# Optimization experiments

Measured on AMD Instinct MI355X. Metric: run time of the kernel, lower is better.

Reference implementation:

```python
"""Hybrid post-norm (DeepNorm) decoder layer with parallel head groups.

One layer = one mixer sub-layer. A single combined input projection of the
shared normalised stream feeds two parallel head groups:
  A) causal Conformer convolution module (GLU -> depthwise conv width 31 ->
     channel LayerNorm -> swish), Mamba-style SiLU-gated;
  B) chunked causal spatial-gating MLP (gMLP SGU, chunks of 128 positions,
     per-head masked lower-triangular 128x128 W_s), Mamba-style SiLU-gated.
Group outputs are concatenated and passed through one output projection; the
residual update is x <- LayerNorm(alpha*x + mix). A per-layer input embedding
p[i] is then projected to D_MODEL, gated by sigmoid of the stream and added.

Inputs:  x (BATCH, SEQ, D_MODEL), p (DEPTH, BATCH, SEQ, 256), weights stacked
         over DEPTH.
Output:  (BATCH, SEQ, D_MODEL)
"""
import jax, jax.numpy as jnp
from jax import lax

D_MODEL = 1024
BATCH = 2
SEQ = 8192
DEPTH = 1

D_PLE = 256
D_MIX = D_MODEL
D_CONV = D_MIX // 2
D_SGU = D_MIX - D_CONV
CONV_WIDTH = 31
N_SGU_HEADS = 8
SGU_HEAD_DIM = D_SGU // N_SGU_HEADS
CHUNK = 128
LN_EPS = 1e-5
ALPHA = (2 * DEPTH) ** 0.25
BETA = (8 * DEPTH) ** -0.25
D_IN = 3 * D_CONV + 3 * D_SGU


def _layer_norm(x, g, b):
    xf = x.astype(jnp.float32)
    mu = jnp.mean(xf, axis=-1, keepdims=True)
    var = jnp.mean(jnp.square(xf - mu), axis=-1, keepdims=True)
    y = (xf - mu) * lax.rsqrt(var + LN_EPS)
    return (y * g.astype(jnp.float32) + b.astype(jnp.float32)).astype(x.dtype)


def _causal_depthwise_conv(a, w, b):
    out = lax.conv_general_dilated(
        a, w[:, None, :].astype(a.dtype),
        window_strides=(1,),
        padding=[(CONV_WIDTH - 1, 0)],
        dimension_numbers=("NWC", "WIO", "NWC"),
        feature_group_count=a.shape[-1])
    return out + b


def _conformer_conv_branch(a_val, a_gate, a_z, conv_w, conv_b, ln_g, ln_b):
    a = a_val * jax.nn.sigmoid(a_gate)
    a = _causal_depthwise_conv(a, conv_w, conv_b)
    a = jax.nn.silu(_layer_norm(a, ln_g, ln_b))
    return a * jax.nn.silu(a_z)


def _chunked_sgu_branch(b_u, b_v, b_z, ln_g, ln_b, w_s, b_s):
    bsz, seq, _ = b_u.shape
    u = jax.nn.gelu(b_u, approximate=False)
    v = _layer_norm(jax.nn.gelu(b_v, approximate=False), ln_g, ln_b)
    vh = v.reshape(bsz, seq // CHUNK, CHUNK, N_SGU_HEADS, SGU_HEAD_DIM)
    mask = jnp.tril(jnp.ones((CHUNK, CHUNK), dtype=bool))
    w = jnp.where(mask[None], w_s, jnp.zeros((), w_s.dtype))
    sv = jnp.einsum("hts,bcshd->bcthd", w, vh)
    sv = sv + jnp.transpose(b_s)[None, None, :, :, None]
    sv = sv.reshape(bsz, seq, D_SGU)
    return (u * sv) * jax.nn.silu(b_z)


def setup_inputs(seed: int = 0) -> dict:
    key = jax.random.key(seed)
    ks = jax.random.split(key, 20)
    f32 = jnp.float32
    nrm = lambda k, shape, s: jax.random.normal(k, shape, f32) * s
    return {
        "x": nrm(ks[0], (BATCH, SEQ, D_MODEL), 1.0),
        "p": nrm(ks[1], (DEPTH, BATCH, SEQ, D_PLE), 1.0),
        "ln_emb_g": 1.0 + nrm(ks[2], (D_MODEL,), 0.02),
        "ln_emb_b": nrm(ks[3], (D_MODEL,), 0.02),
        "w_in": nrm(ks[4], (DEPTH, D_MODEL, D_IN), D_MODEL ** -0.5),
        "conv_w": nrm(ks[5], (DEPTH, CONV_WIDTH, D_CONV), CONV_WIDTH ** -0.5),
        "conv_b": nrm(ks[6], (DEPTH, D_CONV), 0.02),
        "conv_ln_g": 1.0 + nrm(ks[7], (DEPTH, D_CONV), 0.02),
        "conv_ln_b": nrm(ks[8], (DEPTH, D_CONV), 0.02),
        "sgu_ln_g": 1.0 + nrm(ks[9], (DEPTH, D_SGU), 0.02),
        "sgu_ln_b": nrm(ks[10], (DEPTH, D_SGU), 0.02),
        "w_s": nrm(ks[11], (DEPTH, N_SGU_HEADS, CHUNK, CHUNK), CHUNK ** -0.5),
        "b_s": 1.0 + nrm(ks[12], (DEPTH, N_SGU_HEADS, CHUNK), 0.02),
        "w_out": nrm(ks[13], (DEPTH, D_MIX, D_MODEL), BETA * D_MIX ** -0.5),
        "post_ln_g": 1.0 + nrm(ks[14], (DEPTH, D_MODEL), 0.02),
        "post_ln_b": nrm(ks[15], (DEPTH, D_MODEL), 0.02),
        "w_ple": nrm(ks[16], (DEPTH, D_PLE, D_MODEL), D_PLE ** -0.5),
        "w_ple_gate": nrm(ks[17], (DEPTH, D_MODEL, D_MODEL), D_MODEL ** -0.5),
        "b_ple_gate": nrm(ks[18], (DEPTH, D_MODEL), 0.02),
    }


def reference(x, p, ln_emb_g, ln_emb_b, w_in, conv_w, conv_b, conv_ln_g, conv_ln_b,
              sgu_ln_g, sgu_ln_b, w_s, b_s, w_out, post_ln_g, post_ln_b,
              w_ple, w_ple_gate, b_ple_gate):
    splits = [D_CONV, 2 * D_CONV, 3 * D_CONV, 3 * D_CONV + D_SGU, 3 * D_CONV + 2 * D_SGU]
    h = _layer_norm(x, ln_emb_g, ln_emb_b)
    for i in range(DEPTH):
        proj = jnp.einsum("bsd,de->bse", h, w_in[i])
        a_val, a_gate, a_z, b_u, b_v, b_z = jnp.split(proj, splits, axis=-1)
        y_a = _conformer_conv_branch(a_val, a_gate, a_z, conv_w[i], conv_b[i],
                                     conv_ln_g[i], conv_ln_b[i])
        y_b = _chunked_sgu_branch(b_u, b_v, b_z, sgu_ln_g[i], sgu_ln_b[i], w_s[i], b_s[i])
        y = jnp.concatenate([y_a, y_b], axis=-1)
        mix = jnp.einsum("bse,ed->bsd", y, w_out[i])
        h = _layer_norm(ALPHA * h + mix, post_ln_g[i], post_ln_b[i])
        pe = jnp.einsum("bsk,kd->bsd", p[i], w_ple[i])
        gate = jax.nn.sigmoid(jnp.einsum("bsd,de->bse", h, w_ple_gate[i]) + b_ple_gate[i])
        h = h + gate * pe
    return h
```

## Files before the change

kernel.hip:

```cpp
#include <hip/hip_runtime.h>
#include <hip/hip_cooperative_groups.h>
#include <cstdio>
#include <cstdint>
namespace cg = cooperative_groups;
namespace pg8 {
#define PG8_LAS __attribute__((address_space(3)))
typedef unsigned short bf16_t;
typedef short bf16x8 __attribute__((ext_vector_type(8)));
typedef float f32x4 __attribute__((ext_vector_type(4)));
typedef unsigned u32x4 __attribute__((ext_vector_type(4)));
constexpr int BM = 256, BK = 64, HALF = 128, HTB = HALF * BK * 2  , STAGE_BYTES = 8 * HTB, NXCD = 8, WGM = 8;

__host__ __device__ __forceinline__ int lds_byte(int r, int c) { const int st = (r >> 4) * 2 + (c >> 5), rr = r & 15, cc = c & 31, ob = rr * 64 + cc * 2; return st * 1024 + (ob ^ (((ob >> 9) & 1) << 5)); }
__host__ __device__ __forceinline__ void stage_rc(int b, int& R, int& C) { const int st = b / 1024, sb = b % 1024, swz = sb ^ (((sb >> 9) & 1) << 5); R = (st >> 1) * 16 + swz / 64; C = (st & 1) * 32 + (swz % 64) / 2; }
__host__ __device__ __forceinline__ int perm32(int rho) { const int n = rho >> 4, i = rho & 15; return 8 * (i >> 2) + 4 * n + (i & 3); }

struct Unit { int pm, pn; };
struct Gemm { const bf16_t* A; const bf16_t* Bt; int M, N, K; };

struct StaticOrder {
    int nM, nN, nwg, G, c;
    __host__ __device__ void init(int M, int N, int G_, int c_) { nM = M / BM; nN = N / BM; nwg = nM * nN; G = G_; c = c_; }
    __host__ __device__ bool next(int i, Unit& u) const {
        const long L = (long)i * G + c; if (L >= nwg) return false;
// ... 30 lines not shown
#pragma unroll
            for (int n = 0; n < 2; ++n) bv[bj][n] = bias ? *(const f32x4*)(bias + bcol0 + bj * HALF + 4 * n) : (f32x4){0.f, 0.f, 0.f, 0.f};
#pragma unroll
        for (int ai = 0; ai < 2; ++ai)
#pragma unroll
            for (int m = 0; m < 4; ++m) { bf16_t* rowp = base + (size_t)(row0 + ai * HALF + m * 16) * ldc + col0;
#pragma unroll
                for (int bj = 0; bj < 2; ++bj) { f32x4 v0 = acc[ai][bj][m][0] + bv[bj][0], v1 = acc[ai][bj][m][1] + bv[bj][1];
                    if (ACT == 1) { f32x2 a = gelu_pk((f32x2){v0[0], v0[1]}), b = gelu_pk((f32x2){v0[2], v0[3]}), c = gelu_pk((f32x2){v1[0], v1[1]}), d = gelu_pk((f32x2){v1[2], v1[3]});
                        v0 = (f32x4){a.x, a.y, b.x, b.y}; v1 = (f32x4){c.x, c.y, d.x, d.y}; }
                    v0 = v0 * sc; v1 = v1 * sc; u32x4 w; w.x = cvt_pk_bf16(v0[0], v0[1]); w.y = cvt_pk_bf16(v0[2], v0[3]); w.z = cvt_pk_bf16(v1[0], v1[1]); w.w = cvt_pk_bf16(v1[2], v1[3]);
                    *(u32x4*)(rowp + bj * HALF) = w; } }
    }
};
__device__ __forceinline__ float sigm(float x) { return __builtin_amdgcn_rcpf(1.0f + __builtin_amdgcn_exp2f(-1.44269504089f * x)); }
__device__ __forceinline__ f32x4 sigm4(f32x4 v) { return (f32x4){sigm(v[0]), sigm(v[1]), sigm(v[2]), sigm(v[3])}; }
__device__ __forceinline__ f32x4 gelu4(f32x4 v) { const f32x2 a = gelu_pk((f32x2){v[0], v[1]}), b = gelu_pk((f32x2){v[2], v[3]}); return (f32x4){a.x, a.y, b.x, b.y}; }
__device__ __forceinline__ u32x4 pack8(f32x4 v0, f32x4 v1) { u32x4 w; w.x = cvt_pk_bf16(v0[0], v0[1]); w.y = cvt_pk_bf16(v0[2], v0[3]); w.z = cvt_pk_bf16(v1[0], v1[1]); w.w = cvt_pk_bf16(v1[2], v1[3]); return w; }
__device__ __forceinline__ f32x4 unpk_lo(u32x4 w) { return (f32x4){__uint_as_float(w.x << 16), __uint_as_float(w.x & 0xffff0000u), __uint_as_float(w.y << 16), __uint_as_float(w.y & 0xffff0000u)}; }
__device__ __forceinline__ f32x4 unpk_hi(u32x4 w) { return (f32x4){__uint_as_float(w.z << 16), __uint_as_float(w.z & 0xffff0000u), __uint_as_float(w.w << 16), __uint_as_float(w.w & 0xffff0000u)}; }

struct EpiP1 {
    static constexpr bool PERM = true, AFTER_DRAIN = false;
    bf16_t *Ab, *SZ, *UG, *GV;
    __device__ __forceinline__ void operator()(const f32x4 (&acc)[2][2][4][2], const Unit& u, int wr, int wc, int fr, int fq) const {
        const int row0 = u.pm * BM + wr * 64 + fr, pn = u.pn, cl = wc * 32 + 8 * fq;
        if (pn < 4 || (pn >= 6 && pn < 10)) {
            const bool glu = pn < 4; bf16_t* base = glu ? Ab : UG; const int colt = 128 * (glu ? pn : pn - 6) + cl;
#pragma unroll
            for (int ai = 0; ai < 2; ++ai)
#pragma unroll
                for (int m = 0; m < 4; ++m) { bf16_t* rowp = base + (size_t)(row0 + ai * HALF + m * 16) * 512 + colt;
                    const f32x4 v0 = acc[ai][0][m][0], v1 = acc[ai][0][m][1], g0 = acc[ai][1][m][0], g1 = acc[ai][1][m][1];
                    f32x4 o0, o1;
                    if (glu) { o0 = v0 * sigm4(g0); o1 = v1 * sigm4(g1); }
                    else { o0 = gelu4(v0) * (g0 * sigm4(g0)); o1 = gelu4(v1) * (g1 * sigm4(g1)); }
                    *(u32x4*)rowp = pack8(o0, o1); }
        } else {
            const bool sil = pn < 6; bf16_t* base = sil ? SZ : GV; const int colt = 256 * (sil ? pn - 4 : pn - 10) + cl;
#pragma unroll
            for (int ai = 0; ai < 2; ++ai)
#pragma unroll
                for (int m = 0; m < 4; ++m) { bf16_t* rowp = base + (size_t)(row0 + ai * HALF + m * 16) * 512 + colt;
#pragma unroll
                    for (int bj = 0; bj < 2; ++bj) { const f32x4 v0 = acc[ai][bj][m][0], v1 = acc[ai][bj][m][1]; f32x4 o0, o1;
                        if (sil) { o0 = v0 * sigm4(v0); o1 = v1 * sigm4(v1); } else { o0 = gelu4(v0); o1 = gelu4(v1); }
                        *(u32x4*)(rowp + bj * HALF) = pack8(o0, o1); } }
        }
    }
};

struct EpiP3 {
    static constexpr bool PERM = true, AFTER_DRAIN = true;
    const bf16_t* H; float* R; bf16_t* RB; float* statsP; float alpha;
    __device__ __forceinline__ void fused(f32x4 (&acc)[2][2][4][2], const Unit& u, int wr, int wc, int fr, int fq, PG8_LAS unsigned char* lds, int wid, int lane) const {
        PG8_LAS f32x2* P = (PG8_LAS f32x2*)lds;
        const int col0 = u.pn * BM + wc * 32 + 8 * fq;
#pragma unroll
        for (int ai = 0; ai < 2; ++ai)
#pragma unroll
            for (int m = 0; m < 4; ++m) { const int r = ai * HALF + wr * 64 + m * 16 + fr; const size_t off = (size_t)(u.pm * BM + r) * 1024 + col0; float s1 = 0.f, s2 = 0.f;
#pragma unroll
                for (int bj = 0; bj < 2; ++bj) { const u32x4 hh = *(const u32x4*)(H + off + bj * HALF);
                    const f32x4 v0 = acc[ai][bj][m][0] + alpha * unpk_lo(hh), v1 = acc[ai][bj][m][1] + alpha * unpk_hi(hh);
                    *(f32x4*)(R + off + bj * HALF) = v0; *(f32x4*)(R + off + bj * HALF + 4) = v1; *(u32x4*)(RB + off + bj * HALF) = pack8(v0, v1);
                    s1 += (v0[0] + v0[1]) + (v0[2] + v0[3]) + (v1[0] + v1[1]) + (v1[2] + v1[3]);
                    s2 += (v0[0] * v0[0] + v0[1] * v0[1]) + (v0[2] * v0[2] + v0[3] * v0[3]) + (v1[0] * v1[0] + v1[1] * v1[1]) + (v1[2] * v1[2] + v1[3] * v1[3]); }
                s1 += __shfl_xor(s1, 16); s1 += __shfl_xor(s1, 32); s2 += __shfl_xor(s2, 16); s2 += __shfl_xor(s2, 32);
                if (fq == 0) P[r * 4 + wc] = (f32x2){s1, s2}; }
        __syncthreads();
        const int tid = wid * 64 + lane;
        if (tid < 256) { const f32x2 a = P[tid * 4 + 0], b = P[tid * 4 + 1], c = P[tid * 4 + 2], d = P[tid * 4 + 3];
            *(f32x2*)(statsP + (size_t)(u.pm * BM + tid) * 8 + u.pn * 2) = (f32x2){(a.x + b.x) + (c.x + d.x), (a.y + b.y) + (c.y + d.y)}; }
    }
};

struct EpiP4 {
    static constexpr bool PERM = true, AFTER_DRAIN = true;
    const float* R; const bf16_t* PE; const float* statsP; const float* cp1; const float* cp2; const float* bgate; const float* g; const float* b; float* out; float eps;
    __device__ __forceinline__ void fused(f32x4 (&acc)[2][2][4][2], const Unit& u, int wr, int wc, int fr, int fq, PG8_LAS unsigned char* lds, int wid, int lane) const {
        PG8_LAS float* C = (PG8_LAS float*)lds;
        PG8_LAS f32x2* T = (PG8_LAS f32x2*)(lds + 2048);
        const int tid = wid * 64 + lane;
        { const int col = tid & 255, which = tid >> 8; const float* cp = cp1 + which * (16 * 1024); float s = 0.f;
#pragma unroll
          for (int kb = 0; kb < 16; ++kb) s += cp[kb * 1024 + u.pn * BM + col];
          if (which) s += bgate[u.pn * BM + col];
          C[which * 256 + col] = s; }
        if (tid < 256) { const float* sp = statsP + (size_t)(u.pm * BM + tid) * 8; const f32x4 a = *(const f32x4*)sp, bq = *(const f32x4*)(sp + 4);
            const float s1 = (a[0] + a[2]) + (bq[0] + bq[2]), s2 = (a[1] + a[3]) + (bq[1] + bq[3]);
            const float mu = s1 * (1.0f / 1024.0f); float var = s2 * (1.0f / 1024.0f) - mu * mu; var = var < 0.f ? 0.f : var;
            T[tid] = (f32x2){mu, 1.0f / sqrtf(var + eps)}; }
        __syncthreads();
#pragma unroll
        for (int bj = 0; bj < 2; ++bj) {
            const int cl = wc * 32 + 8 * fq + bj * HALF, gc = u.pn * BM + cl;
            const f32x4 c1a = *(const PG8_LAS f32x4*)(C + cl), c1b = *(const PG8_LAS f32x4*)(C + cl + 4), c2a = *(const PG8_LAS f32x4*)(C + 256 + cl), c2b = *(const PG8_LAS f32x4*)(C + 256 + cl + 4);
            const f32x4 ga = *(const f32x4*)(g + gc), gb = *(const f32x4*)(g + gc + 4), ba = *(const f32x4*)(b + gc), bb = *(const f32x4*)(b + gc + 4);
#pragma unroll
            for (int ai = 0; ai < 2; ++ai)
#pragma unroll
                for (int m = 0; m < 4; ++m) { const int r = ai * HALF + wr * 64 + m * 16 + fr; const f32x2 sr = T[r]; const size_t off = (size_t)(u.pm * BM + r) * 1024 + gc;
                    const f32x4 r0 = *(const f32x4*)(R + off), r1 = *(const f32x4*)(R + off + 4); const u32x4 pw = *(const u32x4*)(PE + off);
                    const f32x4 p0 = unpk_lo(pw), p1 = unpk_hi(pw);
                    const f32x4 gp0 = (acc[ai][bj][m][0] - sr.x * c1a) * sr.y + c2a, gp1 = (acc[ai][bj][m][1] - sr.x * c1b) * sr.y + c2b;
                    const f32x4 h0 = (r0 - sr.x) * sr.y * ga + ba, h1 = (r1 - sr.x) * sr.y * gb + bb;
                    *(f32x4*)(out + off) = h0 + sigm4(gp0) * p0; *(f32x4*)(out + off + 4) = h1 + sigm4(gp1) * p1; }
        }
    }
};

template <class Epi, class Sched, bool ALIGN_EPI = false, bool SP2 = false>
__device__ __forceinline__ void gemm_phase(PG8_LAS unsigned char* lds, const Gemm g, const Sched& S, const Epi& E) {
    int tid_ = threadIdx.x; asm volatile("" : "+v"(tid_));
    const int tid = tid_, wid = __builtin_amdgcn_readfirstlane(tid >> 6), lane = tid & 63, wr = wid >> 2, wc = wid & 3, fr = lane & 15, fq = lane >> 4;
    const int K = g.K, nt = K / BK;
    unsigned voffA[2], voffB[2];
#pragma unroll
    for (int i = 0; i < 2; ++i) { int R, C; stage_rc(tid * 16 + i * 8192, R, C); const int Rb = Epi::PERM ? ((R & ~31) + perm32(R & 31)) : R;
        voffA[i] = (unsigned)(R * K + C) * 2u; voffB[i] = (unsigned)(Rb * K + C) * 2u; }
    const size_t kstep = (size_t)(BK * 2);
    const size_t hstep = (size_t)HALF * K * 2;
    const size_t tstep = 2 * hstep;
    const unsigned ldsw = (unsigned)wid * 1024u;
    const int aoff = lds_byte(wr * 64 + fr, fq * 8), boff = lds_byte(wc * 32 + fr, fq * 8);
#define PG8_SA(b, h) (((b) * 2 + (h)) * HTB)
#define PG8_SB(b, h) ((4 + (b) * 2 + (h)) * HTB)
#define PG8_STAGE(bufoff, gbase, voff) do { _Pragma("unroll") for (int _i = 0; _i < 2; ++_i) \
        __builtin_amdgcn_global_load_lds((const unsigned*)((const char*)(gbase) + (voff)[_i]), (PG8_LAS unsigned*)(lds + (bufoff) + ldsw + _i * 8192), 16, 0, 0); } while (0)
#define PG8_LDA(dst, b, h) do { _Pragma("unroll") for (int m = 0; m < 4; ++m) _Pragma("unroll") for (int k = 0; k < 2; ++k) dst[m][k] = *(const PG8_LAS bf16x8*)(lds + PG8_SA(b, h) + aoff + m * 2048 + k * 1024); } while (0)
#define PG8_LDB(dst, b, h) do { _Pragma("unroll") for (int n = 0; n < 2; ++n) _Pragma("unroll") for (int k = 0; k < 2; ++k) dst[n][k] = *(const PG8_LAS bf16x8*)(lds + PG8_SB(b, h) + boff + n * 2048 + k * 1024); } while (0)
#define PG8_MMA(ai, bj, At, Bt) do { __builtin_amdgcn_s_setprio(1); _Pragma("unroll") for (int m = 0; m < 4; ++m) _Pragma("unroll") for (int n = 0; n < 2; ++n) _Pragma("unroll") for (int k = 0; k < 2; ++k) \
        acc[ai][bj][m][n] = __builtin_amdgcn_mfma_f32_16x16x32_bf16(Bt[n][k], At[m][k], acc[ai][bj][m][n], 0, 0, 0); __builtin_amdgcn_s_setprio(0); } while (0)
#define PG8_WAIT_V(n) asm volatile("s_waitcnt vmcnt(" #n ")" ::: "memory")
#define PG8_WAIT_L(n) asm volatile("s_waitcnt lgkmcnt(" #n ")" ::: "memory")
#define PG8_BAR __builtin_amdgcn_s_barrier()
#define PG8_SCHED __builtin_amdgcn_sched_barrier(0)
    Unit cur, nxt; int ui = 0;
    if (!S.next(0, cur)) return;
    f32x4 acc[2][2][4][2];
#pragma unroll
    for (int a = 0; a < 2; ++a)
#pragma unroll
        for (int b = 0; b < 2; ++b)
#pragma unroll
            for (int m = 0; m < 4; ++m)
#pragma unroll
                for (int n = 0; n < 2; ++n) acc[a][b][m][n] = (f32x4){0.f, 0.f, 0.f, 0.f};
    bf16x8 At[4][2], B0[2][2], B1[2][2];
    const char* cA = (const char*)g.A + (size_t)cur.pm * tstep; const char* cB = (const char*)g.Bt + (size_t)cur.pn * tstep;
    S.a_ready(cur);
    if constexpr (SP2) {
        PG8_STAGE(PG8_SB(0, 0), cB, voffB); PG8_STAGE(PG8_SB(0, 1), cB + hstep, voffB); PG8_STAGE(PG8_SA(0, 0), cA, voffA); PG8_STAGE(PG8_SA(0, 1), cA + hstep, voffA);
        if (wr == 1) PG8_BAR;
        PG8_WAIT_V(2); PG8_BAR;
        PG8_STAGE(PG8_SB(1, 0), cB + kstep, voffB); PG8_STAGE(PG8_SA(1, 0), cA + kstep, voffA); PG8_STAGE(PG8_SB(1, 1), cB + hstep + kstep, voffB);
// ... 22 lines not shown
            PG8_LDB(B0, 1, 0); PG8_LDB(B1, 1, 1); PG8_SCHED; PG8_LDA(At, 1, 0); PG8_STAGE(PG8_SA(0, 1), a2 + hstep, voffA);
            PG8_WAIT_V(8); PG8_WAIT_L(0); PG8_BAR; PG8_MMA(0, 0, At, B0); PG8_MMA(0, 1, At, B1); PG8_BAR; PG8_SCHED;
            PG8_LDA(At, 1, 1); PG8_STAGE(PG8_SB(1, 0), b3, voffB); PG8_STAGE(PG8_SB(1, 1), b3 + hstep, voffB); PG8_STAGE(PG8_SA(1, 0), a3, voffA);
            PG8_WAIT_V(8); PG8_WAIT_L(0); PG8_BAR; PG8_MMA(1, 0, At, B0); PG8_MMA(1, 1, At, B1); PG8_BAR; PG8_SCHED;
            } else {
            PG8_LDB(B0, 0, 0); PG8_SCHED; PG8_LDA(At, 0, 0); PG8_STAGE(PG8_SA(1, 1), a1 + hstep, voffA);
            PG8_WAIT_L(8); PG8_BAR; PG8_WAIT_L(0); PG8_MMA(0, 0, At, B0); PG8_BAR; PG8_SCHED;
            PG8_LDB(B1, 0, 1); PG8_STAGE(PG8_SB(0, 0), b2, voffB);
            PG8_BAR; PG8_WAIT_L(0); PG8_MMA(0, 1, At, B1); PG8_BAR;
            PG8_LDA(At, 0, 1); PG8_STAGE(PG8_SA(0, 0), a2, voffA);
            PG8_BAR; PG8_WAIT_L(0); PG8_MMA(1, 0, At, B0); PG8_BAR; PG8_SCHED;
            PG8_STAGE(PG8_SB(0, 1), b2 + hstep, voffB);
            PG8_WAIT_V(6); PG8_BAR; PG8_MMA(1, 1, At, B1); PG8_BAR;
            PG8_LDB(B0, 1, 0); PG8_SCHED; PG8_LDA(At, 1, 0); PG8_STAGE(PG8_SA(0, 1), a2 + hstep, voffA);
            PG8_WAIT_L(8); PG8_BAR; PG8_WAIT_L(0); PG8_MMA(0, 0, At, B0); PG8_BAR; PG8_SCHED;
            PG8_LDB(B1, 1, 1); PG8_STAGE(PG8_SB(1, 0), b3, voffB);
            PG8_BAR; PG8_WAIT_L(0); PG8_MMA(0, 1, At, B1); PG8_BAR;
            PG8_LDA(At, 1, 1); PG8_STAGE(PG8_SA(1, 0), a3, voffA);
            PG8_BAR; PG8_WAIT_L(0); PG8_MMA(1, 0, At, B0); PG8_BAR; PG8_SCHED;
            PG8_STAGE(PG8_SB(1, 1), b3 + hstep, voffB);
            PG8_WAIT_V(6); PG8_BAR; PG8_MMA(1, 1, At, B1); PG8_BAR;
            }
        }
        if constexpr (ALIGN_EPI) { if (wr == 0) PG8_BAR; }
        if constexpr (!Epi::AFTER_DRAIN) { E(acc, cur, wr, wc, fr, fq); S.done(cur); }
        if (!has_next) break;
#pragma unroll
        for (int a = 0; a < 2; ++a)
#pragma unroll
            for (int b = 0; b < 2; ++b)
#pragma unroll
                for (int m = 0; m < 4; ++m)
#pragma unroll
                    for (int n = 0; n < 2; ++n) acc[a][b][m][n] = (f32x4){0.f, 0.f, 0.f, 0.f};
        cur = nxt; cA = nA; cB = nB; ++ui;
        if constexpr (ALIGN_EPI) { if (wr == 1) PG8_BAR; }
    }
    PG8_WAIT_V(0);
    if constexpr (!ALIGN_EPI) { if (wr == 0) PG8_BAR; }
    PG8_BAR;
    if constexpr (Epi::AFTER_DRAIN) { E.fused(acc, cur, wr, wc, fr, fq, lds, wid, lane); S.done(cur); }
#undef PG8_SA
#undef PG8_SB
#undef PG8_STAGE
#undef PG8_LDA
#undef PG8_LDB
#undef PG8_MMA
#undef PG8_WAIT_V
#undef PG8_WAIT_L
#undef PG8_BAR
#undef PG8_SCHED
}
}
#ifndef REP_P0
#define REP_P0 1
#endif
#ifndef REP_P1
#define REP_P1 1
#endif
#ifndef REP_P2
#define REP_P2 1
#endif
#ifndef REP_P3
#define REP_P3 1
#endif
#ifndef REP_P4
#define REP_P4 1
#endif
#ifndef PG8_SP2
#define PG8_SP2 true
#endif
#ifndef PG8_ALIGN
#define PG8_ALIGN true
#endif
#define LAS __attribute__((address_space(3)))
typedef unsigned short bf16;
typedef unsigned v4u __attribute__((ext_vector_type(4)));
typedef unsigned v2u __attribute__((ext_vector_type(2)));
typedef float f32x4 __attribute__((ext_vector_type(4)));
typedef float f32x2 __attribute__((ext_vector_type(2)));
typedef short bf16x8 __attribute__((ext_vector_type(8)));
#define LDS_WAIT() asm volatile("s_waitcnt lgkmcnt(0)" ::: "memory")

constexpr int NWAVES = 8, NTHR = 512;
constexpr int M = 16384, D = 1024, DIN = 3072, DPLE = 256, DC = 512, SEQ = 8192, CHUNK = 128, NHEAD = 8, CW = 31;
constexpr float LN_EPS = 1e-5f, ALPHA = 1.189207115002721f;
constexpr size_t MiB = 1u << 20;
constexpr size_t WS_CP1 = 0, WS_CP2 = 64 * 1024, WS_STATSP = 128 * 1024;
constexpr size_t WS_WSB = 1 * MiB;
constexpr size_t WS_WIN = 2 * MiB, WS_WOUT = 8 * MiB, WS_WG = 10 * MiB, WS_WPLE = 12 * MiB;
constexpr size_t WS_H = 16 * MiB, WS_PB = 48 * MiB, WS_PE = 56 * MiB, WS_Y = 88 * MiB, WS_RB = 120 * MiB;
constexpr size_t WS_AB = 152 * MiB, WS_SZ = 168 * MiB, WS_UG = 184 * MiB, WS_GV = 200 * MiB;
constexpr size_t WS_R = 152 * MiB;
constexpr size_t WS_END = 216 * MiB;
constexpr int LDS_BYTES = 147456;

__device__ __forceinline__ unsigned f2bf(float f) { unsigned u = __builtin_bit_cast(unsigned, f); return (u + 0x7fffu + ((u >> 16) & 1u)) >> 16; }
__device__ __forceinline__ unsigned pk2(float lo, float hi) { return f2bf(lo) | (f2bf(hi) << 16); }
__device__ __forceinline__ float bf_lo(unsigned u) { return __uint_as_float(u << 16); }
__device__ __forceinline__ float bf_hi(unsigned u) { return __uint_as_float(u & 0xffff0000u); }
__device__ __forceinline__ float wave_sum(float v) {
#pragma unroll
    for (int o = 1; o < 64; o <<= 1) v += __shfl_xor(v, o);
    return v;
}
__device__ __forceinline__ float sigm_f(float x) { return __builtin_amdgcn_rcpf(1.0f + __builtin_amdgcn_exp2f(-1.44269504089f * x)); }
// ... 32 lines not shown
    for (;;) {
        sum = 0u; cnt = 0u; mine = 0u;
#pragma unroll
        for (unsigned j = 0; j < 16; ++j) { const unsigned c = xb_ld(&bar[XB_XCNT(j)]); sum += c; cnt += (c > 0u) ? 1u : 0u; mine = (j == x) ? c : mine; }
        if (sum == G) break;
        __builtin_amdgcn_s_sleep(1);
        if ((++sp & 255u) == 0u) { if (xb_ld(&bar[XB_TMO])) break; if (sp > XB_SPIN_CAP) { atomicAdd(&bar[XB_TMO], 1u); break; } }
    }
    nloc = mine > 0u ? mine : 1u; nx = cnt > 0u ? cnt : 1u;
}

__device__ __forceinline__ void xcd_barrier(const XcdBarrier& b) {
    asm volatile("s_waitcnt vmcnt(0)" ::: "memory");
    __syncthreads();
    if (threadIdx.x == 0) {
        unsigned* bar = b.bar;
        __builtin_amdgcn_s_waitcnt(0);
        unsigned nloc = b.st[0], nx = b.st[1];
        if (nloc == 0u) { xcd_barrier_complete(bar, b.x, nloc, nx); b.st[0] = nloc; b.st[1] = nx; }
        const unsigned old = xb_add(&bar[XB_XSUB(b.x)], 1u);
        const unsigned gen = old / nloc;
        if (old + 1u == (gen + 1u) * nloc) {
            __builtin_amdgcn_fence(__ATOMIC_RELEASE, "agent");
            asm volatile("s_waitcnt vmcnt(0)" ::: "memory");
            const unsigned og = xb_add(&bar[XB_TOP], 1u);
            const unsigned tg = og / nx;
            if (og + 1u == (tg + 1u) * nx) xb_add(&bar[XB_TOPGEN], 1u);
            else XB_SPIN(xb_ld(&bar[XB_TOPGEN]) == tg, bar);
            __builtin_amdgcn_fence(__ATOMIC_ACQUIRE, "agent");
            xb_add(&bar[XB_XGEN(b.x)], 1u);
            asm volatile("s_waitcnt vmcnt(0)" ::: "memory");
        } else {
            XB_SPIN(xb_ld(&bar[XB_XGEN(b.x)]) == gen, bar);
            __builtin_amdgcn_fence(__ATOMIC_ACQUIRE, "agent");
            asm volatile("s_waitcnt vmcnt(0)" ::: "memory");
        }
    }
    __syncthreads();
}

struct Args { const float* in[19]; float* out; unsigned char* ws; };

__device__ __forceinline__ int win_map(int n) {
    const int seg = n >> 9, o = n & 511, blk = o >> 7, w = o & 127;
    if (seg == 0) return 256 * blk + w;
    if (seg == 1) return 256 * blk + 128 + w;
    if (seg == 2) return 1024 + o;
    if (seg == 3) return 1536 + 256 * blk + w;
    if (seg == 5) return 1536 + 256 * blk + 128 + w;
    return 2560 + o;
}
template <bool GATE>
__device__ __forceinline__ void tr_item(const float* W, int K, int N, bf16* WT, int drow, LAS float* scr, int k0, int n0, int lane, const float* g, const float* b, float* cp1, float* cp2) {
#pragma unroll 8
    for (int i = 0; i < 32; ++i) { const int kk = 2 * i + (lane >> 5); scr[kk * 33 + (lane & 31)] = W[(size_t)(k0 + kk) * N + n0 + (lane & 31)]; }
    LDS_WAIT(); asm volatile("" ::: "memory");
    const int c = lane & 7;
    float gs[8];
#pragma unroll
    for (int e = 0; e < 8; ++e) gs[e] = GATE ? g[k0 + 8 * c + e] : 1.0f;
#pragma unroll
    for (int j = 0; j < 4; ++j) { const int n = (lane >> 3) + 8 * j; const LAS float* s = scr + (8 * c) * 33 + n;
        v4u o; o.x = pk2(s[0 * 33] * gs[0], s[1 * 33] * gs[1]); o.y = pk2(s[2 * 33] * gs[2], s[3 * 33] * gs[3]); o.z = pk2(s[4 * 33] * gs[4], s[5 * 33] * gs[5]); o.w = pk2(s[6 * 33] * gs[6], s[7 * 33] * gs[7]);
        *(v4u*)(WT + (size_t)(drow + n) * K + k0 + 8 * c) = o; }
    if (GATE) { const int n = lane & 31, half = lane >> 5; float s1 = 0.f, s2 = 0.f;
#pragma unroll 8
        for (int kk = 0; kk < 32; ++kk) { const int k = 32 * half + kk; const float w = scr[k * 33 + n]; s1 += g[k0 + k] * w; s2 += b[k0 + k] * w; }
        s1 += __shfl_xor(s1, 32); s2 += __shfl_xor(s2, 32);
        if (lane < 32) { cp1[(k0 >> 6) * N + n0 + n] = s1; cp2[(k0 >> 6) * N + n0 + n] = s2; } }
    LDS_WAIT(); asm volatile("" ::: "memory");
}

__device__ __forceinline__ void p0_prologue(const Args& a, LAS unsigned char* lds, int wave, int lane) {
    unsigned char* ws = a.ws;
    LAS float* scr = (LAS float*)(lds + wave * 16384);
    const int gw = blockIdx.x * NWAVES + wave, NGW = gridDim.x * NWAVES;
    constexpr int I_IN = (D / 64) * (DIN / 32), I_OUT = (D / 64) * (D / 32), I_G = I_OUT, I_PLE = (DPLE / 64) * (D / 32);
    constexpr int NITEMS = I_IN + I_OUT + I_G + I_PLE;
    for (int it = gw; it < NITEMS; it += NGW) {
        int r = it;
        if (r < I_IN) { const int nblk = DIN / 32, kb = r / nblk, nb = r % nblk; tr_item<false>(a.in[4], D, DIN, (bf16*)(ws + WS_WIN), win_map(32 * nb), scr, 64 * kb, 32 * nb, lane, nullptr, nullptr, nullptr, nullptr); continue; } r -= I_IN;
        if (r < I_OUT) { const int nblk = D / 32, kb = r / nblk, nb = r % nblk; tr_item<false>(a.in[13], D, D, (bf16*)(ws + WS_WOUT), 32 * nb, scr, 64 * kb, 32 * nb, lane, nullptr, nullptr, nullptr, nullptr); continue; } r -= I_OUT;
        if (r < I_G) { const int nblk = D / 32, kb = r / nblk, nb = r % nblk; tr_item<true>(a.in[17], D, D, (bf16*)(ws + WS_WG), 32 * nb, scr, 64 * kb, 32 * nb, lane, a.in[14], a.in[15], (float*)(ws + WS_CP1), (float*)(ws + WS_CP2)); continue; } r -= I_G;
        { const int nblk = D / 32, kb = r / nblk, nb = r % nblk; tr_item<false>(a.in[16], DPLE, D, (bf16*)(ws + WS_WPLE), 32 * nb, scr, 64 * kb, 32 * nb, lane, nullptr, nullptr, nullptr, nullptr); }
    }
    {
        const float* x = a.in[0]; bf16* H = (bf16*)(ws + WS_H);
        f32x4 gg[4], bb[4];
#pragma unroll
        for (int j = 0; j < 4; ++j) { gg[j] = *(const f32x4*)(a.in[2] + 4 * lane + 256 * j); bb[j] = *(const f32x4*)(a.in[3] + 4 * lane + 256 * j); }
        for (int m = gw; m < M; m += NGW) {
            const f32x4* xr = (const f32x4*)(x + (size_t)m * D) + lane;
            f32x4 v[4]; float s = 0.f;
#pragma unroll
            for (int j = 0; j < 4; ++j) { v[j] = xr[64 * j]; s += (v[j][0] + v[j][1]) + (v[j][2] + v[j][3]); }
            const float mean = wave_sum(s) * (1.f / D); float s2 = 0.f;
#pragma unroll
            for (int j = 0; j < 4; ++j) { v[j] = v[j] - mean; s2 += (v[j][0] * v[j][0] + v[j][1] * v[j][1]) + (v[j][2] * v[j][2] + v[j][3] * v[j][3]); }
            const float rstd = 1.f / sqrtf(wave_sum(s2) * (1.f / D) + LN_EPS);
            v2u* o8 = (v2u*)(H + (size_t)m * D) + lane;
#pragma unroll
            for (int j = 0; j < 4; ++j) { const f32x4 y = v[j] * rstd * gg[j] + bb[j]; o8[64 * j] = (v2u){pk2(y[0], y[1]), pk2(y[2], y[3])}; }
        }
    }
    {
        const float* p = a.in[1]; bf16* Pb = (bf16*)(ws + WS_PB);
        const int gt = blockIdx.x * NTHR + threadIdx.x, NGT = gridDim.x * NTHR;
        for (int i = gt; i < M * DPLE / 8; i += NGT) { const f32x4 a0 = *(const f32x4*)(p + (size_t)i * 8), a1 = *(const f32x4*)(p + (size_t)i * 8 + 4);
            *(v4u*)(Pb + (size_t)i * 8) = (v4u){pk2(a0[0], a0[1]), pk2(a0[2], a0[3]), pk2(a1[0], a1[1]), pk2(a1[2], a1[3])}; }
        const float* wsrc = a.in[11]; bf16* Wsb = (bf16*)(ws + WS_WSB);
        for (int i = gt; i < NHEAD * CHUNK * CHUNK / 8; i += NGT) { const int t = (i >> 4) & 127, s0 = (i & 15) * 8;
            const f32x4 a0 = *(const f32x4*)(wsrc + (size_t)i * 8), a1 = *(const f32x4*)(wsrc + (size_t)i * 8 + 4);
            float e[8] = {a0[0], a0[1], a0[2], a0[3], a1[0], a1[1], a1[2], a1[3]};
#pragma unroll
            for (int k = 0; k < 8; ++k) e[k] = (s0 + k <= t) ? e[k] : 0.f;
            *(v4u*)(Wsb + (size_t)i * 8) = (v4u){pk2(e[0], e[1]), pk2(e[2], e[3]), pk2(e[4], e[5]), pk2(e[6], e[7])}; }
    }
}

template <int J> struct ConvStep {
    static __device__ __forceinline__ void run(f32x2 (&acc)[16], const f32x2 (&w)[CW], const LAS unsigned char* p) {
        const unsigned d = *(const LAS unsigned*)(p + J * 1024); const f32x2 v = (f32x2){bf_lo(d), bf_hi(d)};
#pragma unroll
        for (int k = 0; k < CW; ++k) { const int t = J - k; if (t >= 0 && t < 16) acc[t] += w[k] * v; }
        ConvStep<J + 1>::run(acc, w, p);
    }
};
template <> struct ConvStep<46> { static __device__ __forceinline__ void run(f32x2 (&)[16], const f32x2 (&)[CW], const LAS unsigned char*) {} };
__device__ __forceinline__ void conv_item(LAS unsigned char* lds, int it, const bf16* Ab, const bf16* SZ, bf16* Y, const f32x2 (&w)[CW], f32x2 cb,
                                          const float* lng, const float* lnb, int tid, int wave, int lane) {
    const int m0 = it * 32, t0 = m0 & (SEQ - 1);
    LAS unsigned char* in = lds; LAS float* outt = (LAS float*)(lds + 65536);
    {
        v4u v[8];
#pragma unroll
        for (int i = 0; i < 8; ++i) { const int q = tid + i * NTHR, row = q >> 6, c16 = q & 63; v[i] = (v4u){0u, 0u, 0u, 0u};
            if (q < 62 * 64 && t0 - 30 + row >= 0) v[i] = *(const v4u*)(Ab + (size_t)(m0 - 30 + row) * DC + c16 * 8); }
#pragma unroll
        for (int i = 0; i < 8; ++i) { const int q = tid + i * NTHR, row = q >> 6, c16 = q & 63; if (q < 62 * 64) *(LAS v4u*)(in + row * 1024 + c16 * 16) = v[i]; }
    }
    __syncthreads();
    const int cp = tid & 255, rh = tid >> 8;
    f32x2 acc[16];
#pragma unroll
    for (int t = 0; t < 16; ++t) acc[t] = (f32x2){0.f, 0.f};
    ConvStep<0>::run(acc, w, in + (16 * rh) * 1024 + cp * 4);
#pragma unroll
    for (int t = 0; t < 16; ++t) *(LAS f32x2*)(outt + (16 * rh + t) * DC + 2 * cp) = acc[t] + cb;
    __syncthreads();
    {
        f32x4 gg[2], bb[2]; v2u zz[4][2];
#pragma unroll
        for (int j = 0; j < 2; ++j) { const int c = 4 * lane + 256 * j; gg[j] = *(const f32x4*)(lng + c); bb[j] = *(const f32x4*)(lnb + c);
#pragma unroll
            for (int rr = 0; rr < 4; ++rr) zz[rr][j] = *(const v2u*)(SZ + (size_t)(m0 + 4 * wave + rr) * DC + c); }
#pragma unroll
        for (int rr = 0; rr < 4; ++rr) { const int row = 4 * wave + rr; const size_t m = (size_t)(m0 + row);
            f32x4 v[2]; float s = 0.f;
#pragma unroll
            for (int j = 0; j < 2; ++j) { v[j] = *(const LAS f32x4*)(outt + row * DC + 4 * lane + 256 * j); s += (v[j][0] + v[j][1]) + (v[j][2] + v[j][3]); }
            const float mean = wave_sum(s) * (1.f / DC); float s2 = 0.f;
#pragma unroll
            for (int j = 0; j < 2; ++j) { v[j] = v[j] - mean; s2 += (v[j][0] * v[j][0] + v[j][1] * v[j][1]) + (v[j][2] * v[j][2] + v[j][3] * v[j][3]); }
            const float rstd = 1.f / sqrtf(wave_sum(s2) * (1.f / DC) + LN_EPS);
#pragma unroll
            for (int j = 0; j < 2; ++j) { const int c = 4 * lane + 256 * j;
                f32x4 y = v[j] * rstd * gg[j] + bb[j];
                y = (f32x4){y[0] * sigm_f(y[0]), y[1] * sigm_f(y[1]), y[2] * sigm_f(y[2]), y[3] * sigm_f(y[3])};
                y = y * (f32x4){bf_lo(zz[rr][j].x), bf_hi(zz[rr][j].x), bf_lo(zz[rr][j].y), bf_hi(zz[rr][j].y)};
                *(v2u*)(Y + m * D + c) = (v2u){pk2(y[0], y[1]), pk2(y[2], y[3])}; } }
    }
    __syncthreads();
}

__device__ __forceinline__ void sgu_item(LAS unsigned char* lds, int it, const bf16* GV, const bf16* UG, const bf16* Wsb, const float* bs, const float* lng, const float* lnb, bf16* Y,
                                         int tid, int wave, int lane) {
    constexpr int RS = 516;
    const int c = it >> 1, hh = it & 1, m0 = c * CHUNK;
    {
        const f32x4 g0 = *(const f32x4*)(lng + 8 * lane), g1 = *(const f32x4*)(lng + 8 * lane + 4), b0 = *(const f32x4*)(lnb + 8 * lane), b1 = *(const f32x4*)(lnb + 8 * lane + 4);
        v4u raw[16];
#pragma unroll
        for (int i = 0; i < 16; ++i) raw[i] = *(const v4u*)(GV + (size_t)(m0 + 16 * wave + i) * DC + 8 * lane);
#pragma unroll
        for (int i = 0; i < 16; ++i) {
            f32x4 x0 = (f32x4){bf_lo(raw[i].x), bf_hi(raw[i].x), bf_lo(raw[i].y), bf_hi(raw[i].y)}, x1 = (f32x4){bf_lo(raw[i].z), bf_hi(raw[i].z), bf_lo(raw[i].w), bf_hi(raw[i].w)};
            const float s = (x0[0] + x0[1]) + (x0[2] + x0[3]) + (x1[0] + x1[1]) + (x1[2] + x1[3]);
            const float mean = wave_sum(s) * (1.f / DC);
            x0 = x0 - mean; x1 = x1 - mean;
            const float q = (x0[0] * x0[0] + x0[1] * x0[1]) + (x0[2] * x0[2] + x0[3] * x0[3]) + (x1[0] * x1[0] + x1[1] * x1[1]) + (x1[2] * x1[2] + x1[3] * x1[3]);
            const float rstd = 1.f / sqrtf(wave_sum(q) * (1.f / DC) + LN_EPS);
            x0 = x0 * rstd * g0 + b0; x1 = x1 * rstd * g1 + b1;
            if ((lane >> 5) == hh) { LAS unsigned* dst = (LAS unsigned*)(lds + (16 * wave + i) * RS + (lane & 31) * 16);
                dst[0] = pk2(x0[0], x0[1]); dst[1] = pk2(x0[2], x0[3]); dst[2] = pk2(x1[0], x1[1]); dst[3] = pk2(x1[2], x1[3]); }
        }
    }
    __syncthreads();
    {
        const int hl = wave >> 1, dh = wave & 1, h = 4 * hh + hl, dbase = hl * 64 + dh * 32, fr = lane & 15, q = lane >> 4;
        bf16x8 vf[2][4];
#pragma unroll
        for (int nb = 0; nb < 2; ++nb)
#pragma unroll
            for (int ks = 0; ks < 4; ++ks)
#pragma unroll
                for (int jj = 0; jj < 8; ++jj) vf[nb][ks][jj] = (short)*(const LAS unsigned short*)(lds + (32 * ks + 8 * q + jj) * RS + 2 * (dbase + 16 * nb + fr));
        f32x4 acc[8][2];
#pragma unroll
        for (int tb = 0; tb < 8; ++tb) { acc[tb][0] = (f32x4){0.f, 0.f, 0.f, 0.f}; acc[tb][1] = (f32x4){0.f, 0.f, 0.f, 0.f}; }
#pragma unroll
        for (int tb = 0; tb < 8; ++tb)
#pragma unroll
            for (int ks = 0; ks < 4; ++ks) if (ks <= (tb >> 1)) {
                const bf16x8 wf = *(const bf16x8*)(Wsb + ((size_t)(h * CHUNK + 16 * tb + fr)) * CHUNK + 32 * ks + 8 * q);
                acc[tb][0] = __builtin_amdgcn_mfma_f32_16x16x32_bf16(vf[0][ks], wf, acc[tb][0], 0, 0, 0);
                acc[tb][1] = __builtin_amdgcn_mfma_f32_16x16x32_bf16(vf[1][ks], wf, acc[tb][1], 0, 0, 0); }
#pragma unroll
        for (int tb = 0; tb < 8; ++tb) { const int t = 16 * tb + fr; const float bias = bs[h * CHUNK + t]; const size_t m = (size_t)(m0 + t);
#pragma unroll
            for (int nb = 0; nb < 2; ++nb) { const int col = 256 * hh + dbase + 16 * nb + 4 * q;
                const v2u ug = *(const v2u*)(UG + m * DC + col);
                const f32x4 o = (acc[tb][nb] + bias) * (f32x4){bf_lo(ug.x), bf_hi(ug.x), bf_lo(ug.y), bf_hi(ug.y)};
                *(v2u*)(Y + m * D + DC + col) = (v2u){pk2(o[0], o[1]), pk2(o[2], o[3])}; } }
    }
    __syncthreads();
}

__device__ __forceinline__ void p2_mixer(const Args& a, LAS unsigned char* lds, int tid, int wave, int lane) {
    unsigned char* ws = a.ws;
    const bf16* Ab = (const bf16*)(ws + WS_AB); const bf16* SZ = (const bf16*)(ws + WS_SZ); const bf16* UG = (const bf16*)(ws + WS_UG); const bf16* GV = (const bf16*)(ws + WS_GV);
    bf16* Y = (bf16*)(ws + WS_Y);
    for (int it = blockIdx.x; it < M / CHUNK * 2; it += gridDim.x)
        sgu_item(lds, it, GV, UG, (const bf16*)(ws + WS_WSB), a.in[12], a.in[9], a.in[10], Y, tid, wave, lane);
    {
        const int cp = tid & 255;
        f32x2 w[CW];
#pragma unroll
        for (int k = 0; k < CW; ++k) w[k] = *(const f32x2*)(a.in[5] + k * DC + 2 * cp);
        const f32x2 cb = *(const f32x2*)(a.in[6] + 2 * cp);
        for (int it = blockIdx.x; it < M / 32; it += gridDim.x)
            conv_item(lds, it, Ab, SZ, Y, w, cb, a.in[7], a.in[8], tid, wave, lane);
    }
}

__global__ void __launch_bounds__(NTHR, 2) fwd_megakernel(Args a) {
    extern __shared__ __attribute__((aligned(16))) unsigned char lds_raw[];
    LAS unsigned char* lds = (LAS unsigned char*)lds_raw;
    cg::grid_group grid = cg::this_grid();
#define FRESH_IDS int tid = threadIdx.x; asm volatile("" : "+v"(tid)); const int lane = tid & 63, wave = __builtin_amdgcn_readfirstlane(tid >> 6); (void)lane; (void)wave;
    unsigned char* ws = a.ws;
    const int G = gridDim.x;
    if (threadIdx.x < 32) ((LAS unsigned*)(lds + MISC_OFF))[threadIdx.x] = 0u;
    __syncthreads();
    const XcdBarrier bar = xcd_barrier_post((unsigned*)(ws + WS_BAR), (volatile LAS unsigned*)(lds + MISC_OFF));
    if (ws == nullptr) grid.sync();
#define GRID_BAR() xcd_barrier(bar)

#ifndef NO_P0
    for (int rep = 0; rep < REP_P0; ++rep) { FRESH_IDS p0_prologue(a, lds, wave, lane); }
#endif
    GRID_BAR();

#ifndef NO_P1
    for (int rep = 0; rep < REP_P1; ++rep) {
#ifndef NO_PE
    {
        pg8::Gemm g{(const bf16*)(ws + WS_PB), (const bf16*)(ws + WS_WPLE), M, D, DPLE}; pg8::StaticOrder S; S.init(M, D, G, (int)blockIdx.x);
        pg8::EpiBf16<0> E{(bf16*)(ws + WS_PE), D, nullptr, 0, 0, 1.f};
        pg8::gemm_phase<pg8::EpiBf16<0>, pg8::StaticOrder, PG8_ALIGN, PG8_SP2>(lds, g, S, E);
    }
#endif
#ifndef NO_IN
    {
        pg8::Gemm g{(const bf16*)(ws + WS_H), (const bf16*)(ws + WS_WIN), M, DIN, D}; pg8::StaticOrder S; S.init(M, DIN, G, (int)blockIdx.x);
        pg8::EpiP1 E{(bf16*)(ws + WS_AB), (bf16*)(ws + WS_SZ), (bf16*)(ws + WS_UG), (bf16*)(ws + WS_GV)};
        pg8::gemm_phase<pg8::EpiP1, pg8::StaticOrder, PG8_ALIGN, PG8_SP2>(lds, g, S, E);
    }
#endif
    }
#endif
    GRID_BAR();

#ifndef NO_P2
    for (int rep = 0; rep < REP_P2; ++rep) { FRESH_IDS p2_mixer(a, lds, tid, wave, lane); }
#endif
    GRID_BAR();

#ifndef NO_P3
    for (int rep = 0; rep < REP_P3; ++rep)
    {
        pg8::Gemm g{(const bf16*)(ws + WS_Y), (const bf16*)(ws + WS_WOUT), M, D, D}; pg8::StaticOrder S; S.init(M, D, G, (int)blockIdx.x);
        pg8::EpiP3 E{(const bf16*)(ws + WS_H), (float*)(ws + WS_R), (bf16*)(ws + WS_RB), (float*)(ws + WS_STATSP), ALPHA};
        pg8::gemm_phase<pg8::EpiP3, pg8::StaticOrder, false, PG8_SP2>(lds, g, S, E);
    }
#endif
    GRID_BAR();

#ifndef NO_P4
    for (int rep = 0; rep < REP_P4; ++rep)
    {
        pg8::Gemm g{(const bf16*)(ws + WS_RB), (const bf16*)(ws + WS_WG), M, D, D}; pg8::StaticOrder S; S.init(M, D, G, (int)blockIdx.x);
        pg8::EpiP4 E{(const float*)(ws + WS_R), (const bf16*)(ws + WS_PE), (const float*)(ws + WS_STATSP), (const float*)(ws + WS_CP1), (const float*)(ws + WS_CP2), a.in[18], a.in[14], a.in[15], a.out, LN_EPS};
        pg8::gemm_phase<pg8::EpiP4, pg8::StaticOrder, false, PG8_SP2>(lds, g, S, E);
    }
#endif
}

extern "C" void kernel_launch(void* const* d_in, const int* in_sizes, int n_in, void* d_out, int out_size, void* d_ws, size_t ws_size, hipStream_t stream) {
    static int grid = 0;
    if (grid == 0) {
        if (n_in != 19 || in_sizes[0] != M * D || out_size != M * D || ws_size < WS_END) { fprintf(stderr, "kernel_launch: unexpected shapes (n_in %d, in0 %d, out %d, ws %zu)\n", n_in, n_in > 0 ? in_sizes[0] : -1, out_size, ws_size); grid = -1; return; }
        int dev = 0, cus = 0, per_cu = 0;
        if (hipGetDevice(&dev) != hipSuccess || hipDeviceGetAttribute(&cus, hipDeviceAttributeMultiprocessorCount, dev) != hipSuccess) { fprintf(stderr, "kernel_launch: device query failed\n"); grid = -1; return; }
        if (hipFuncSetAttribute((const void*)fwd_megakernel, hipFuncAttributeMaxDynamicSharedMemorySize, LDS_BYTES) != hipSuccess) { fprintf(stderr, "kernel_launch: hipFuncSetAttribute failed\n"); grid = -1; return; }
        if (hipOccupancyMaxActiveBlocksPerMultiprocessor(&per_cu, (const void*)fwd_megakernel, NTHR, LDS_BYTES) != hipSuccess || per_cu < 1) { fprintf(stderr, "kernel_launch: occupancy query says %d\n", per_cu); per_cu = 1; }
        (void)hipGetLastError();
        grid = cus * 1;
    }
    if (grid < 0) return;
    Args a{};
    for (int i = 0; i < 19; ++i) a.in[i] = (const float*)d_in[i];
    a.out = (float*)d_out; a.ws = (unsigned char*)d_ws;
    if (hipMemsetAsync((char*)d_ws + WS_BAR, 0, BAR_ZERO_BYTES, stream) != hipSuccess) { fprintf(stderr, "kernel_launch: memset failed\n"); return; }
    void* args[] = {&a};
    hipError_t e = hipLaunchCooperativeKernel((const void*)fwd_megakernel, dim3(grid), dim3(NTHR), args, LDS_BYTES, stream);
    if (e != hipSuccess) fprintf(stderr, "kernel_launch: cooperative launch failed: %s (grid %d)\n", hipGetErrorString(e), grid);
}
```

Before: 345.4 us.

## Drop fp32 residual buffer, prefetch SGU weights, dual-row LayerNorm, full unroll

The post-mixer residual is no longer written as fp32. The final epilogue re-reads the bf16 copy already produced for the gate GEMM, which removes one fp32 write and one fp32 read of an M×1024 buffer. The SGU item now loads its W_s fragments, bias and gate values into registers before the barrier, the input LayerNorm processes two rows per wave iteration to expose more memory parallelism, and the transpose loop is fully unrolled. The main risks are precision loss from rounding the residual to bf16 before the final LayerNorm, and higher register pressure from holding 20 weight fragments in the SGU item.

```diff
diff --git a/kernel.hip b/kernel.hip
--- a/kernel.hip
+++ b/kernel.hip
@@ -106,7 +106,7 @@
 
 struct EpiP3 {
     static constexpr bool PERM = true, AFTER_DRAIN = true;
-    const bf16_t* H; float* R; bf16_t* RB; float* statsP; float alpha;
+    const bf16_t* H; bf16_t* RB; float* statsP; float alpha;
     __device__ __forceinline__ void fused(f32x4 (&acc)[2][2][4][2], const Unit& u, int wr, int wc, int fr, int fq, PG8_LAS unsigned char* lds, int wid, int lane) const {
         PG8_LAS f32x2* P = (PG8_LAS f32x2*)lds;
         const int col0 = u.pn * BM + wc * 32 + 8 * fq;
@@ -117,7 +117,7 @@
 #pragma unroll
                 for (int bj = 0; bj < 2; ++bj) { const u32x4 hh = *(const u32x4*)(H + off + bj * HALF);
                     const f32x4 v0 = acc[ai][bj][m][0] + alpha * unpk_lo(hh), v1 = acc[ai][bj][m][1] + alpha * unpk_hi(hh);
-                    *(f32x4*)(R + off + bj * HALF) = v0; *(f32x4*)(R + off + bj * HALF + 4) = v1; *(u32x4*)(RB + off + bj * HALF) = pack8(v0, v1);
+                    *(u32x4*)(RB + off + bj * HALF) = pack8(v0, v1);
                     s1 += (v0[0] + v0[1]) + (v0[2] + v0[3]) + (v1[0] + v1[1]) + (v1[2] + v1[3]);
                     s2 += (v0[0] * v0[0] + v0[1] * v0[1]) + (v0[2] * v0[2] + v0[3] * v0[3]) + (v1[0] * v1[0] + v1[1] * v1[1]) + (v1[2] * v1[2] + v1[3] * v1[3]); }
                 s1 += __shfl_xor(s1, 16); s1 += __shfl_xor(s1, 32); s2 += __shfl_xor(s2, 16); s2 += __shfl_xor(s2, 32);
@@ -131,7 +131,7 @@
 
 struct EpiP4 {
     static constexpr bool PERM = true, AFTER_DRAIN = true;
-    const float* R; const bf16_t* PE; const float* statsP; const float* cp1; const float* cp2; const float* bgate; const float* g; const float* b; float* out; float eps;
+    const bf16_t* RB; const bf16_t* PE; const float* statsP; const float* cp1; const float* cp2; const float* bgate; const float* g; const float* b; float* out; float eps;
     __device__ __forceinline__ void fused(f32x4 (&acc)[2][2][4][2], const Unit& u, int wr, int wc, int fr, int fq, PG8_LAS unsigned char* lds, int wid, int lane) const {
         PG8_LAS float* C = (PG8_LAS float*)lds;
         PG8_LAS f32x2* T = (PG8_LAS f32x2*)(lds + 2048);
@@ -155,7 +155,7 @@
             for (int ai = 0; ai < 2; ++ai)
 #pragma unroll
                 for (int m = 0; m < 4; ++m) { const int r = ai * HALF + wr * 64 + m * 16 + fr; const f32x2 sr = T[r]; const size_t off = (size_t)(u.pm * BM + r) * 1024 + gc;
-                    const f32x4 r0 = *(const f32x4*)(R + off), r1 = *(const f32x4*)(R + off + 4); const u32x4 pw = *(const u32x4*)(PE + off);
+                    const u32x4 rw = *(const u32x4*)(RB + off); const f32x4 r0 = unpk_lo(rw), r1 = unpk_hi(rw); const u32x4 pw = *(const u32x4*)(PE + off);
                     const f32x4 p0 = unpk_lo(pw), p1 = unpk_hi(pw);
                     const f32x4 gp0 = (acc[ai][bj][m][0] - sr.x * c1a) * sr.y + c2a, gp1 = (acc[ai][bj][m][1] - sr.x * c1b) * sr.y + c2b;
                     const f32x4 h0 = (r0 - sr.x) * sr.y * ga + ba, h1 = (r1 - sr.x) * sr.y * gb + bb;
@@ -284,6 +284,12 @@
 #undef PG8_SCHED
 }
 }
+#ifndef REP_SGU
+#define REP_SGU 1
+#endif
+#ifndef REP_CONV
+#define REP_CONV 1
+#endif
 #ifndef REP_P0
 #define REP_P0 1
 #endif
@@ -422,7 +428,7 @@
 }
 template <bool GATE>
 __device__ __forceinline__ void tr_item(const float* W, int K, int N, bf16* WT, int drow, LAS float* scr, int k0, int n0, int lane, const float* g, const float* b, float* cp1, float* cp2) {
-#pragma unroll 8
+#pragma unroll
     for (int i = 0; i < 32; ++i) { const int kk = 2 * i + (lane >> 5); scr[kk * 33 + (lane & 31)] = W[(size_t)(k0 + kk) * N + n0 + (lane & 31)]; }
     LDS_WAIT(); asm volatile("" ::: "memory");
     const int c = lane & 7;
@@ -459,18 +465,27 @@
         f32x4 gg[4], bb[4];
 #pragma unroll
         for (int j = 0; j < 4; ++j) { gg[j] = *(const f32x4*)(a.in[2] + 4 * lane + 256 * j); bb[j] = *(const f32x4*)(a.in[3] + 4 * lane + 256 * j); }
-        for (int m = gw; m < M; m += NGW) {
-            const f32x4* xr = (const f32x4*)(x + (size_t)m * D) + lane;
-            f32x4 v[4]; float s = 0.f;
-#pragma unroll
-            for (int j = 0; j < 4; ++j) { v[j] = xr[64 * j]; s += (v[j][0] + v[j][1]) + (v[j][2] + v[j][3]); }
-            const float mean = wave_sum(s) * (1.f / D); float s2 = 0.f;
-#pragma unroll
-            for (int j = 0; j < 4; ++j) { v[j] = v[j] - mean; s2 += (v[j][0] * v[j][0] + v[j][1] * v[j][1]) + (v[j][2] * v[j][2] + v[j][3] * v[j][3]); }
-            const float rstd = 1.f / sqrtf(wave_sum(s2) * (1.f / D) + LN_EPS);
+        for (int m = gw; m < M; m += 2 * NGW) {
+            const int m2 = m + NGW; const bool has2 = m2 < M;
+            const f32x4* xr = (const f32x4*)(x + (size_t)m * D) + lane; const f32x4* xr2 = (const f32x4*)(x + (size_t)(has2 ? m2 : m) * D) + lane;
+            f32x4 v[4], u[4]; float s = 0.f, t = 0.f;
+#pragma unroll
+            for (int j = 0; j < 4; ++j) v[j] = xr[64 * j];
+#pragma unroll
+            for (int j = 0; j < 4; ++j) u[j] = xr2[64 * j];
+#pragma unroll
+            for (int j = 0; j < 4; ++j) { s += (v[j][0] + v[j][1]) + (v[j][2] + v[j][3]); t += (u[j][0] + u[j][1]) + (u[j][2] + u[j][3]); }
+            const float mean = wave_sum(s) * (1.f / D), mean2 = wave_sum(t) * (1.f / D); float s2 = 0.f, t2 = 0.f;
+#pragma unroll
+            for (int j = 0; j < 4; ++j) { v[j] = v[j] - mean; s2 += (v[j][0] * v[j][0] + v[j][1] * v[j][1]) + (v[j][2] * v[j][2] + v[j][3] * v[j][3]);
+                                          u[j] = u[j] - mean2; t2 += (u[j][0] * u[j][0] + u[j][1] * u[j][1]) + (u[j][2] * u[j][2] + u[j][3] * u[j][3]); }
+            const float rstd = 1.f / sqrtf(wave_sum(s2) * (1.f / D) + LN_EPS), rstd2 = 1.f / sqrtf(wave_sum(t2) * (1.f / D) + LN_EPS);
             v2u* o8 = (v2u*)(H + (size_t)m * D) + lane;
 #pragma unroll
             for (int j = 0; j < 4; ++j) { const f32x4 y = v[j] * rstd * gg[j] + bb[j]; o8[64 * j] = (v2u){pk2(y[0], y[1]), pk2(y[2], y[3])}; }
+            if (has2) { v2u* o9 = (v2u*)(H + (size_t)m2 * D) + lane;
+#pragma unroll
+                for (int j = 0; j < 4; ++j) { const f32x4 y = u[j] * rstd2 * gg[j] + bb[j]; o9[64 * j] = (v2u){pk2(y[0], y[1]), pk2(y[2], y[3])}; } }
         }
     }
     {
@@ -565,9 +580,21 @@
                 dst[0] = pk2(x0[0], x0[1]); dst[1] = pk2(x0[2], x0[3]); dst[2] = pk2(x1[0], x1[1]); dst[3] = pk2(x1[2], x1[3]); }
         }
     }
+    bf16x8 wf[20]; v2u ugv[8][2]; float biasv[8];
+    const int hl = wave >> 1, dh = wave & 1, h = 4 * hh + hl, dbase = hl * 64 + dh * 32, fr = lane & 15, q = lane >> 4;
+    {
+        int n = 0;
+#pragma unroll
+        for (int tb = 0; tb < 8; ++tb)
+#pragma unroll
+            for (int ks = 0; ks < 4; ++ks) if (ks <= (tb >> 1)) { wf[n] = *(const bf16x8*)(Wsb + ((size_t)(h * CHUNK + 16 * tb + fr)) * CHUNK + 32 * ks + 8 * q); ++n; }
+#pragma unroll
+        for (int tb = 0; tb < 8; ++tb) { const int t = 16 * tb + fr; biasv[tb] = bs[h * CHUNK + t];
+#pragma unroll
+            for (int nb = 0; nb < 2; ++nb) ugv[tb][nb] = *(const v2u*)(UG + (size_t)(m0 + t) * DC + 256 * hh + dbase + 16 * nb + 4 * q); }
+    }
     __syncthreads();
     {
-        const int hl = wave >> 1, dh = wave & 1, h = 4 * hh + hl, dbase = hl * 64 + dh * 32, fr = lane & 15, q = lane >> 4;
         bf16x8 vf[2][4];
 #pragma unroll
         for (int nb = 0; nb < 2; ++nb)
@@ -578,19 +605,18 @@
         f32x4 acc[8][2];
 #pragma unroll
         for (int tb = 0; tb < 8; ++tb) { acc[tb][0] = (f32x4){0.f, 0.f, 0.f, 0.f}; acc[tb][1] = (f32x4){0.f, 0.f, 0.f, 0.f}; }
+        int n = 0;
 #pragma unroll
         for (int tb = 0; tb < 8; ++tb)
 #pragma unroll
             for (int ks = 0; ks < 4; ++ks) if (ks <= (tb >> 1)) {
-                const bf16x8 wf = *(const bf16x8*)(Wsb + ((size_t)(h * CHUNK + 16 * tb + fr)) * CHUNK + 32 * ks + 8 * q);
-                acc[tb][0] = __builtin_amdgcn_mfma_f32_16x16x32_bf16(vf[0][ks], wf, acc[tb][0], 0, 0, 0);
-                acc[tb][1] = __builtin_amdgcn_mfma_f32_16x16x32_bf16(vf[1][ks], wf, acc[tb][1], 0, 0, 0); }
-#pragma unroll
-        for (int tb = 0; tb < 8; ++tb) { const int t = 16 * tb + fr; const float bias = bs[h * CHUNK + t]; const size_t m = (size_t)(m0 + t);
-#pragma unroll
-            for (int nb = 0; nb < 2; ++nb) { const int col = 256 * hh + dbase + 16 * nb + 4 * q;
-                const v2u ug = *(const v2u*)(UG + m * DC + col);
-                const f32x4 o = (acc[tb][nb] + bias) * (f32x4){bf_lo(ug.x), bf_hi(ug.x), bf_lo(ug.y), bf_hi(ug.y)};
+                acc[tb][0] = __builtin_amdgcn_mfma_f32_16x16x32_bf16(vf[0][ks], wf[n], acc[tb][0], 0, 0, 0);
+                acc[tb][1] = __builtin_amdgcn_mfma_f32_16x16x32_bf16(vf[1][ks], wf[n], acc[tb][1], 0, 0, 0); ++n; }
+#pragma unroll
+        for (int tb = 0; tb < 8; ++tb) { const int t = 16 * tb + fr; const size_t m = (size_t)(m0 + t);
+#pragma unroll
+            for (int nb = 0; nb < 2; ++nb) { const int col = 256 * hh + dbase + 16 * nb + 4 * q; const v2u ug = ugv[tb][nb];
+                const f32x4 o = (acc[tb][nb] + biasv[tb]) * (f32x4){bf_lo(ug.x), bf_hi(ug.x), bf_lo(ug.y), bf_hi(ug.y)};
                 *(v2u*)(Y + m * D + DC + col) = (v2u){pk2(o[0], o[1]), pk2(o[2], o[3])}; } }
     }
     __syncthreads();
@@ -600,6 +626,7 @@
     unsigned char* ws = a.ws;
     const bf16* Ab = (const bf16*)(ws + WS_AB); const bf16* SZ = (const bf16*)(ws + WS_SZ); const bf16* UG = (const bf16*)(ws + WS_UG); const bf16* GV = (const bf16*)(ws + WS_GV);
     bf16* Y = (bf16*)(ws + WS_Y);
+    for (int rep = 0; rep < REP_SGU; ++rep)
     for (int it = blockIdx.x; it < M / CHUNK * 2; it += gridDim.x)
         sgu_item(lds, it, GV, UG, (const bf16*)(ws + WS_WSB), a.in[12], a.in[9], a.in[10], Y, tid, wave, lane);
     {
@@ -608,6 +635,7 @@
 #pragma unroll
         for (int k = 0; k < CW; ++k) w[k] = *(const f32x2*)(a.in[5] + k * DC + 2 * cp);
         const f32x2 cb = *(const f32x2*)(a.in[6] + 2 * cp);
+        for (int rep = 0; rep < REP_CONV; ++rep)
         for (int it = blockIdx.x; it < M / 32; it += gridDim.x)
             conv_item(lds, it, Ab, SZ, Y, w, cb, a.in[7], a.in[8], tid, wave, lane);
     }
@@ -660,7 +688,7 @@
     for (int rep = 0; rep < REP_P3; ++rep)
     {
         pg8::Gemm g{(const bf16*)(ws + WS_Y), (const bf16*)(ws + WS_WOUT), M, D, D}; pg8::StaticOrder S; S.init(M, D, G, (int)blockIdx.x);
-        pg8::EpiP3 E{(const bf16*)(ws + WS_H), (float*)(ws + WS_R), (bf16*)(ws + WS_RB), (float*)(ws + WS_STATSP), ALPHA};
+        pg8::EpiP3 E{(const bf16*)(ws + WS_H), (bf16*)(ws + WS_RB), (float*)(ws + WS_STATSP), ALPHA};
         pg8::gemm_phase<pg8::EpiP3, pg8::StaticOrder, false, PG8_SP2>(lds, g, S, E);
     }
 #endif
@@ -670,7 +698,7 @@
     for (int rep = 0; rep < REP_P4; ++rep)
     {
         pg8::Gemm g{(const bf16*)(ws + WS_RB), (const bf16*)(ws + WS_WG), M, D, D}; pg8::StaticOrder S; S.init(M, D, G, (int)blockIdx.x);
-        pg8::EpiP4 E{(const float*)(ws + WS_R), (const bf16*)(ws + WS_PE), (const float*)(ws + WS_STATSP), (const float*)(ws + WS_CP1), (const float*)(ws + WS_CP2), a.in[18], a.in[14], a.in[15], a.out, LN_EPS};
+        pg8::EpiP4 E{(const bf16*)(ws + WS_RB), (const bf16*)(ws + WS_PE), (const float*)(ws + WS_STATSP), (const float*)(ws + WS_CP1), (const float*)(ws + WS_CP2), a.in[18], a.in[14], a.in[15], a.out, LN_EPS};
         pg8::gemm_phase<pg8::EpiP4, pg8::StaticOrder, false, PG8_SP2>(lds, g, S, E);
     }
 #endif
```

Result: faster. 331.0 us (-4.2%).
